# Performance work log

Hardware: AMD Instinct MI355X
Metric: run time of the kernel (lower is better)

## Reference

```python
"""Hybrid diffusion / flow-matching backbone: 4 layers over latent tokens with an un-noised context prefix.

Inputs:
  x      (BATCH, SEQ, D_MODEL)      noisy latent tokens on a flattened GRID_W-wide grid
  c      (BATCH, D_MODEL)           per-sample conditioning vector (timestep + pooled condition)
  ctx    (BATCH, CTX_LEN, D_MODEL)  context tokens (same trunk weights, modulated by c_ctx)
  c_ctx  (D_MODEL,)                 learned constant conditioning vector for context tokens
  plus per-layer weights.
Output:
  (BATCH, SEQ, D_MODEL) final-RMSNorm latent stream.

Even layers: one combined input projection feeding parallel head groups of
  multi-head latent attention (low-rank q / kv, decoupled 2-D axial rotary key) and a
  multi-scale centred pooling mixer; outputs concatenated into one output projection.
Odd layers: FNet-style Fourier mixing (real part of 2-D DFT over positions x group channels,
  4 channel groups) followed by a linear map.
Every layer: adaLN-modulated RMSNorm pre-norm, gated residual, squared-ReLU MLP.
"""
import jax, jax.numpy as jnp
from jax import lax

D_MODEL = 2048
BATCH = 4
SEQ = 8192
DEPTH = 4

GRID_W = 64
CTX_LEN = 256
N_MLA_HEADS = 8
Q_RANK = 512
KV_RANK = 256
QK_NOPE = 128
QK_ROPE = 64
V_HEAD = 128
QK_HEAD = QK_NOPE + QK_ROPE
ATTN_SCALE = QK_HEAD ** -0.5
MLA_IN = Q_RANK + KV_RANK + QK_ROPE
MLA_OUT = N_MLA_HEADS * V_HEAD
Q_BLOCK = 128
ROPE_AXIS = QK_ROPE // 2
ROPE_FREQS = ROPE_AXIS // 2
ROPE_THETA = 10000.0
POOL_WIDTH = D_MODEL // 2
POOL_WINDOWS = (2, 4, 8, 16)
POOL_GROUPS = len(POOL_WINDOWS)
POOL_GROUP = POOL_WIDTH // POOL_GROUPS
IN_WIDTH = MLA_IN + POOL_WIDTH
EVEN_MIX_WIDTH = MLA_OUT + POOL_WIDTH
FOURIER_GROUPS = 4
FOURIER_GROUP = D_MODEL // FOURIER_GROUPS
D_FF = 4 * D_MODEL
EPS = 1e-6
N_EVEN = (DEPTH + 1) // 2
N_ODD = DEPTH // 2


def rmsnorm(x, g):
    xf = x.astype(jnp.float32)
    y = xf * lax.rsqrt(jnp.mean(xf * xf, axis=-1, keepdims=True) + EPS)
    return (y * g.astype(jnp.float32)).astype(x.dtype)


def modulate(h, shift, scale):
    return h * (1 + scale) + shift


def axial_rope_tables(n):
    rows = n // GRID_W
    r = jnp.broadcast_to(jnp.arange(rows, dtype=jnp.float32)[:, None], (rows, GRID_W)).reshape(n)
    col = jnp.broadcast_to(jnp.arange(GRID_W, dtype=jnp.float32)[None, :], (rows, GRID_W)).reshape(n)
    inv = ROPE_THETA ** (-2.0 * jnp.arange(ROPE_FREQS, dtype=jnp.float32) / ROPE_AXIS)
    ang = jnp.stack([r[:, None] * inv, col[:, None] * inv], axis=1)
    ang = jnp.broadcast_to(ang[:, :, None, :], (n, 2, 2, ROPE_FREQS)).reshape(n, QK_ROPE)
    return jnp.cos(ang), jnp.sin(ang)


def rotate_half_axial(x):
    xr = x.reshape(x.shape[:-1] + (2, 2, ROPE_FREQS))
    return jnp.concatenate([-xr[..., 1:, :], xr[..., :1, :]], axis=-2).reshape(x.shape)


def apply_rope(x, cos, sin):
    return x * cos + rotate_half_axial(x) * sin


def mla_queries(p, q_norm, w_uq):
    b, n, _ = p.shape
    q = (rmsnorm(p[..., :Q_RANK], q_norm) @ w_uq).reshape(b, n, N_MLA_HEADS, QK_HEAD)
    return q[..., :QK_NOPE], q[..., QK_NOPE:]


def mla_keys(p, kv_norm, w_ukv):
    b, n, _ = p.shape
    kv_lat = p[..., Q_RANK:Q_RANK + KV_RANK]
    k_rope = p[..., Q_RANK + KV_RANK:MLA_IN]
    kv = (rmsnorm(kv_lat, kv_norm) @ w_ukv).reshape(b, n, N_MLA_HEADS, QK_NOPE + V_HEAD)
    return kv[..., :QK_NOPE], k_rope, kv[..., QK_NOPE:]


def attend(qn, qr, kn, kr, v):
    s = jnp.einsum('bqhd,bkhd->bhqk', qn, kn) + jnp.einsum('bqhr,bkr->bhqk', qr, kr)
    p = jax.nn.softmax(s.astype(jnp.float32) * ATTN_SCALE, axis=-1).astype(v.dtype)
    return jnp.einsum('bhqk,bkhd->bqhd', p, v)


def latent_attention(qn, qr, kn, kr, v):
    b, n, h, _ = qn.shape
    nb = n // Q_BLOCK

    def to_blocks(t):
        return jnp.moveaxis(t.reshape((b, nb, Q_BLOCK) + t.shape[2:]), 1, 0)

    out = lax.map(lambda qs: attend(qs[0], qs[1], kn, kr, v), (to_blocks(qn), to_blocks(qr)))
    return jnp.moveaxis(out, 0, 1).reshape(b, n, h * V_HEAD)


def multiscale_pool(u, w_pool, pool_scale):
    b, n, _ = u.shape
    ug = u.reshape(b, n, POOL_GROUPS, POOL_GROUP).astype(jnp.float32)
    cs = jnp.concatenate([jnp.zeros((b, 1, POOL_GROUPS, POOL_GROUP), jnp.float32),
                          jnp.cumsum(ug, axis=1)], axis=1)
    t = jnp.arange(n)
    means = []
    for gi, w in enumerate(POOL_WINDOWS):
        lo = jnp.clip(t - w // 2, 0, n)
        hi = jnp.clip(t + w // 2, 0, n)
        cg = cs[:, :, gi]
        means.append((cg[:, hi] - cg[:, lo]) / (hi - lo).astype(jnp.float32)[None, :, None])
    pooled = (jnp.stack(means, axis=2) - ug).astype(u.dtype)
    y = jnp.einsum('bngc,gcd->bngd', pooled, w_pool)
    return y.reshape(b, n, POOL_WIDTH) * pool_scale


def even_mixer(hx, hc, w_in, q_norm, w_uq, kv_norm, w_ukv, w_pool, pool_scale, w_out, cos, sin, ctx_out):
    px = hx @ w_in
    pc = hc @ w_in
    qn, qr = mla_queries(px, q_norm, w_uq)
    kn, kr, v = mla_keys(px, kv_norm, w_ukv)
    ckn, ckr, cv = mla_keys(pc, kv_norm, w_ukv)
    qr = apply_rope(qr, cos[:, None, :], sin[:, None, :])
    kr = apply_rope(kr, cos, sin)
    kn_all = jnp.concatenate([ckn, kn], axis=1)
    kr_all = jnp.concatenate([ckr, kr], axis=1)
    v_all = jnp.concatenate([cv, v], axis=1)
    attn_x = latent_attention(qn, qr, kn_all, kr_all, v_all)
    pool_x = multiscale_pool(px[..., MLA_IN:], w_pool, pool_scale)
    yx = jnp.concatenate([attn_x, pool_x], axis=-1) @ w_out
    if not ctx_out:
        return yx, None
    b, l, _ = hc.shape
    cqn, cqr = mla_queries(pc, q_norm, w_uq)
    attn_c = attend(cqn, cqr, ckn, ckr, cv).reshape(b, l, MLA_OUT)
    pool_c = multiscale_pool(pc[..., MLA_IN:], w_pool, pool_scale)
    yc = jnp.concatenate([attn_c, pool_c], axis=-1) @ w_out
    return yx, yc


def fourier_mixer(h, w_out):
    b, n, _ = h.shape
    hg = h.astype(jnp.float32).reshape(b, n, FOURIER_GROUPS, FOURIER_GROUP)
    f = jnp.fft.fftn(hg, axes=(1, 3), norm='ortho').real
    return f.reshape(b, n, D_MODEL).astype(h.dtype) @ w_out


def sq_relu_mlp(h, w1, w2):
    return jnp.square(jax.nn.relu(h @ w1)) @ w2


def setup_inputs(seed: int = 0) -> dict:
    key = jax.random.key(seed)
    ks = jax.random.split(key, 20)

    def nrm(k, shape, scale):
        return jax.random.normal(k, shape, jnp.float32) * scale

    return {
        'x': nrm(ks[0], (BATCH, SEQ, D_MODEL), 1.0),
        'c': nrm(ks[1], (BATCH, D_MODEL), 1.0),
        'ctx': nrm(ks[2], (BATCH, CTX_LEN, D_MODEL), 1.0),
        'c_ctx': nrm(ks[3], (D_MODEL,), 1.0),
        'w_mod': nrm(ks[4], (DEPTH, D_MODEL, 6 * D_MODEL), 0.5 * D_MODEL ** -0.5),
        'b_mod': nrm(ks[5], (DEPTH, 6 * D_MODEL), 0.02),
        'norm1': 1.0 + nrm(ks[6], (DEPTH, D_MODEL), 0.05),
        'norm2': 1.0 + nrm(ks[7], (DEPTH, D_MODEL), 0.05),
        'w_in': nrm(ks[8], (N_EVEN, D_MODEL, IN_WIDTH), D_MODEL ** -0.5),
        'q_norm': 1.0 + nrm(ks[9], (N_EVEN, Q_RANK), 0.05),
        'w_uq': nrm(ks[10], (N_EVEN, Q_RANK, N_MLA_HEADS * QK_HEAD), Q_RANK ** -0.5),
        'kv_norm': 1.0 + nrm(ks[11], (N_EVEN, KV_RANK), 0.05),
        'w_ukv': nrm(ks[12], (N_EVEN, KV_RANK, N_MLA_HEADS * (QK_NOPE + V_HEAD)), KV_RANK ** -0.5),
        'w_pool': nrm(ks[13], (N_EVEN, POOL_GROUPS, POOL_GROUP, POOL_GROUP), POOL_GROUP ** -0.5),
        'pool_scale': 1.0 + nrm(ks[14], (N_EVEN, POOL_WIDTH), 0.1),
        'w_out_even': nrm(ks[15], (N_EVEN, EVEN_MIX_WIDTH, D_MODEL), EVEN_MIX_WIDTH ** -0.5),
        'w_out_odd': nrm(ks[16], (N_ODD, D_MODEL, D_MODEL), D_MODEL ** -0.5),
        'w_mlp1': nrm(ks[17], (DEPTH, D_MODEL, D_FF), D_MODEL ** -0.5),
        'w_mlp2': nrm(ks[18], (DEPTH, D_FF, D_MODEL), D_FF ** -0.5),
        'final_norm': 1.0 + nrm(ks[19], (D_MODEL,), 0.05),
    }


def reference(x, c, ctx, c_ctx, w_mod, b_mod, norm1, norm2, w_in, q_norm, w_uq, kv_norm, w_ukv,
              w_pool, pool_scale, w_out_even, w_out_odd, w_mlp1, w_mlp2, final_norm):
    n = x.shape[1]
    cos, sin = axial_rope_tables(n)
    cos = cos.astype(x.dtype)
    sin = sin.astype(x.dtype)
    for l in range(DEPTH):
        last = l == DEPTH - 1
        even = l % 2 == 0
        i = l // 2
        mod_x = (jax.nn.silu(c) @ w_mod[l] + b_mod[l])[:, None, :]
        sh1, sc1, g1, sh2, sc2, g2 = jnp.split(mod_x, 6, axis=-1)
        hx = modulate(rmsnorm(x, norm1[l]), sh1, sc1)
        need_ctx = (not last) or even
        if need_ctx:
            mod_c = jax.nn.silu(c_ctx) @ w_mod[l] + b_mod[l]
            csh1, csc1, cg1, csh2, csc2, cg2 = jnp.split(mod_c, 6, axis=-1)
            hc = modulate(rmsnorm(ctx, norm1[l]), csh1, csc1)
        if even:
            yx, yc = even_mixer(hx, hc, w_in[i], q_norm[i], w_uq[i], kv_norm[i], w_ukv[i],
                                w_pool[i], pool_scale[i], w_out_even[i], cos, sin, not last)
        else:
            yx = fourier_mixer(hx, w_out_odd[i])
            yc = None if last else fourier_mixer(hc, w_out_odd[i])
        x = x + g1 * yx
        x = x + g2 * sq_relu_mlp(modulate(rmsnorm(x, norm2[l]), sh2, sc2), w_mlp1[l], w_mlp2[l])
        if not last:
            ctx = ctx + cg1 * yc
            ctx = ctx + cg2 * sq_relu_mlp(modulate(rmsnorm(ctx, norm2[l]), csh2, csc2),
                                          w_mlp1[l], w_mlp2[l])
    return rmsnorm(x, final_norm)
```

## Files before the change

### kernel.hip

```cpp
#include <hip/hip_runtime.h>
#include <cstdio>
#include <cstdint>

#define LAS __attribute__((address_space(3)))
#define GAS __attribute__((address_space(1)))
typedef unsigned short bf16;
typedef short bf16x8 __attribute__((ext_vector_type(8)));
typedef short s16x4 __attribute__((ext_vector_type(4)));
typedef float f32x2 __attribute__((ext_vector_type(2)));
typedef float f32x4 __attribute__((ext_vector_type(4)));
typedef float f32x16 __attribute__((ext_vector_type(16)));
typedef unsigned u32x2 __attribute__((ext_vector_type(2)));
typedef unsigned u32x4 __attribute__((ext_vector_type(4)));

constexpr int D = 2048, NB = 4, SEQ = 8192, CTXL = 256, DEPTH = 4;
constexpr int TX = NB * SEQ, TC = NB * CTXL, T = TX + TC;
constexpr int NH = 8, QR = 512, KVR = 256, DN = 128, DR = 64, DV = 128, DQK = DN + DR;
constexpr int MLA_IN = QR + KVR + DR, PW = 1024, INW = MLA_IN + PW, INWP = 2048;
constexpr int DFF = 8192, NKEY = SEQ + CTXL, MODW = 6 * D, NMOD = 5;
constexpr float EPS = 1e-6f;
constexpr float ATTN_SCALE = 0.07216878364870322f;

__device__ __forceinline__ unsigned cvt_pk_bf16(float lo, float hi) { unsigned r; asm volatile("v_cvt_pk_bf16_f32 %0, %1, %2" : "=v"(r) : "v"(lo), "v"(hi)); return r; }
__device__ __forceinline__ float bf2f(unsigned short h) { return __builtin_bit_cast(float, (unsigned)h << 16); }
// ... 49 lines not shown
};
struct EpiNormStore {
    static constexpr bool PERM = true;
    bf16* O; long ld; const u64* st; const float* bias; int ldb;
    __device__ __forceinline__ void operator()(const f32x4 (&acc)[2][2][4][2], const Unit& u, int wr, int wc, int fr, int fq) const {
        const long row0 = (long)u.pm * BM + wr * 64 + fr; const int col0 = u.pn * BM + wc * 32 + 8 * fq; const int j = u.pm < 128 ? (u.pm >> 5) : 4;
        f32x4 bv[2][2];
#pragma unroll
        for (int bj = 0; bj < 2; ++bj)
#pragma unroll
            for (int n = 0; n < 2; ++n) bv[bj][n] = *(const f32x4*)(bias + (long)j * ldb + col0 + bj * HALF + 4 * n);
        float rsa[8]; u64 sva[8];
#pragma unroll
        for (int rg = 0; rg < 8; ++rg) sva[rg] = st[row0 + (rg >> 2) * HALF + (rg & 3) * 16];
        __builtin_amdgcn_sched_barrier(0);
#pragma unroll
        for (int rg = 0; rg < 8; ++rg) rsa[rg] = rs_from(sva[rg]);
#pragma unroll
        for (int ai = 0; ai < 2; ++ai)
#pragma unroll
            for (int m = 0; m < 4; ++m) { const long row = row0 + ai * HALF + m * 16; const float rs = rsa[ai * 4 + m]; bf16* rowp = O + row * ld + col0;
#pragma unroll
                for (int bj = 0; bj < 2; ++bj) { const f32x4 v0 = acc[ai][bj][m][0] * rs + bv[bj][0], v1 = acc[ai][bj][m][1] * rs + bv[bj][1];
                    u32x4 w; w.x = cvt_pk_bf16(v0[0], v0[1]); w.y = cvt_pk_bf16(v0[2], v0[3]); w.z = cvt_pk_bf16(v1[0], v1[1]); w.w = cvt_pk_bf16(v1[2], v1[3]);
                    *(u32x4*)(rowp + bj * HALF) = w; } }
    }
};
struct EpiAct {
    static constexpr bool PERM = true;
    bf16* O; const u64* st; const float* bias;
    __device__ __forceinline__ void operator()(const f32x4 (&acc)[2][2][4][2], const Unit& u, int wr, int wc, int fr, int fq) const {
        bf16* base = O + (((long)u.pm * (DFF / 32) + u.pn * 8 + wc) * 256 + wr * 64 + fr) * 32 + 8 * fq;
        const int j = u.pm < 128 ? (u.pm >> 5) : 4; const int col0 = u.pn * BM + wc * 32 + 8 * fq; const long row0 = (long)u.pm * BM + wr * 64 + fr;
        f32x4 bv[2][2];
#pragma unroll
        for (int bj = 0; bj < 2; ++bj)
#pragma unroll
            for (int n = 0; n < 2; ++n) bv[bj][n] = *(const f32x4*)(bias + (long)j * DFF + col0 + bj * HALF + 4 * n);
        float rsa[8]; u64 sva[8];
#pragma unroll
        for (int rg = 0; rg < 8; ++rg) sva[rg] = st[row0 + (rg >> 2) * HALF + (rg & 3) * 16];
        __builtin_amdgcn_sched_barrier(0);
#pragma unroll
        for (int rg = 0; rg < 8; ++rg) rsa[rg] = rs_from(sva[rg]);
#pragma unroll
        for (int ai = 0; ai < 2; ++ai)
#pragma unroll
            for (int m = 0; m < 4; ++m) { const float rs = rsa[ai * 4 + m];
#pragma unroll
                for (int bj = 0; bj < 2; ++bj) { f32x4 v0 = acc[ai][bj][m][0] * rs + bv[bj][0], v1 = acc[ai][bj][m][1] * rs + bv[bj][1];
#pragma unroll
                    for (int e = 0; e < 4; ++e) { const float a = fmaxf(v0[e], 0.f), b = fmaxf(v1[e], 0.f); v0[e] = a * a; v1[e] = b * b; }
                    u32x4 w; w.x = cvt_pk_bf16(v0[0], v0[1]); w.y = cvt_pk_bf16(v0[2], v0[3]); w.z = cvt_pk_bf16(v1[0], v1[1]); w.w = cvt_pk_bf16(v1[2], v1[3]);
                    *(u32x4*)(base + ((long)bj * 4 * 256 + ai * HALF + m * 16) * 32) = w; } }
    }
};
struct EpiKV {
    static constexpr bool PERM = true;
    bf16* KB; bf16* VB;
    __device__ __forceinline__ void operator()(const f32x4 (&acc)[2][2][4][2], const Unit& u, int wr, int wc, int fr, int fq) const {
        const int b = u.pm < 128 ? (u.pm >> 5) : (u.pm - 128); const int key0 = u.pm < 128 ? 256 + (u.pm & 31) * 256 : 0;
        const long kr0 = (long)b * NKEY + key0 + wr * 64 + fr; const int c0 = wc * 32 + 8 * fq;
#pragma unroll
        for (int ai = 0; ai < 2; ++ai)
#pragma unroll
            for (int m = 0; m < 4; ++m) { const long kr = kr0 + ai * HALF + m * 16;
#pragma unroll
                for (int bj = 0; bj < 2; ++bj) { const f32x4 v0 = acc[ai][bj][m][0], v1 = acc[ai][bj][m][1];
                    u32x4 w; w.x = cvt_pk_bf16(v0[0], v0[1]); w.y = cvt_pk_bf16(v0[2], v0[3]); w.z = cvt_pk_bf16(v1[0], v1[1]); w.w = cvt_pk_bf16(v1[2], v1[3]);
                    bf16* p = bj == 0 ? KB + kr * (NH * DQK) + u.pn * DQK + c0 : VB + kr * (NH * DV) + u.pn * DV + c0;
                    *(u32x4*)p = w; } }
    }
};
struct EpiPool {
    static constexpr bool PERM = true;
    bf16* CAT; const float* pscale;
    __device__ __forceinline__ void operator()(const f32x4 (&acc)[2][2][4][2], const Unit& u, int wr, int wc, int fr, int fq) const {
        const long row0 = (long)u.pm * BM + wr * 64 + fr; const int col0 = u.pn * BM + wc * 32 + 8 * fq;
        f32x4 sv[2][2];
#pragma unroll
        for (int bj = 0; bj < 2; ++bj)
#pragma unroll
            for (int n = 0; n < 2; ++n) sv[bj][n] = *(const f32x4*)(pscale + col0 + bj * HALF + 4 * n);
#pragma unroll
        for (int ai = 0; ai < 2; ++ai)
#pragma unroll
            for (int m = 0; m < 4; ++m) { bf16* rowp = CAT + (row0 + ai * HALF + m * 16) * D + PW + col0;
#pragma unroll
                for (int bj = 0; bj < 2; ++bj) { const f32x4 v0 = acc[ai][bj][m][0] * sv[bj][0], v1 = acc[ai][bj][m][1] * sv[bj][1];
                    u32x4 w; w.x = cvt_pk_bf16(v0[0], v0[1]); w.y = cvt_pk_bf16(v0[2], v0[3]); w.z = cvt_pk_bf16(v1[0], v1[1]); w.w = cvt_pk_bf16(v1[2], v1[3]);
                    *(u32x4*)(rowp + bj * HALF) = w; } }
    }
};
struct EpiQ {
    static constexpr bool PERM = false;
    bf16* Q; const f32x2* rope;
    __device__ __forceinline__ void operator()(const f32x4 (&acc)[2][2][4][2], const Unit& u, int wr, int wc, int fr, int fq) const {
        const bool isx = u.pm < 128; const f32x2* __restrict__ rope = this->rope; bf16* __restrict__ Q = this->Q;
#pragma unroll
        for (int ai = 0; ai < 2; ++ai)
#pragma unroll
            for (int m = 0; m < 4; ++m) { const int row = u.pm * BM + ai * HALF + wr * 64 + m * 16 + fr; const int t = row & (SEQ - 1); const int pos0 = t >> 6, pos1 = t & 63;
#pragma unroll
                for (int bj = 0; bj < 2; ++bj) { const int cb = u.pn * BM + bj * HALF + wc * 32; const int dd = cb % DQK;
                    f32x4 v0 = acc[ai][bj][m][0], v1 = acc[ai][bj][m][1];
                    if (dd >= DN && isx) { const int pos = ((dd - DN) >> 5) ? pos1 : pos0; const f32x4* rp = (const f32x4*)(rope + pos * 16 + 4 * fq);
                        const f32x4 r0 = rp[0], r1 = rp[1];
                        const float c[4] = {r0[0], r0[2], r1[0], r1[2]}, s[4] = {r0[1], r0[3], r1[1], r1[3]};
#pragma unroll
                        for (int e = 0; e < 4; ++e) { const float x0 = v0[e], x1 = v1[e]; v0[e] = x0 * c[e] - x1 * s[e]; v1[e] = x1 * c[e] + x0 * s[e]; } }
                    bf16* p = Q + (long)row * (NH * DQK) + cb + 4 * fq;
                    u32x2 w0, w1; w0.x = cvt_pk_bf16(v0[0], v0[1]); w0.y = cvt_pk_bf16(v0[2], v0[3]); w1.x = cvt_pk_bf16(v1[0], v1[1]); w1.y = cvt_pk_bf16(v1[2], v1[3]);
                    *(u32x2*)p = w0; *(u32x2*)(p + 16) = w1; } }
    }
};
struct EpiResid {
    static constexpr bool PERM = false;
    const float* Xin; float* Xout; const float* gate;
    __device__ __forceinline__ void operator()(const f32x4 (&acc)[2][2][4][2], const Unit& u, int wr, int wc, int fr, int fq) const {
        const int j = u.pm < 128 ? (u.pm >> 5) : 4; const float* gp = gate + (long)j * MODW; const int col0 = u.pn * BM + wc * 32 + 4 * fq;
        f32x4 gv[2][2];
#pragma unroll
        for (int bj = 0; bj < 2; ++bj)
#pragma unroll
            for (int n = 0; n < 2; ++n) gv[bj][n] = *(const f32x4*)(gp + col0 + bj * HALF + n * 16);
#pragma unroll
        for (int ai = 0; ai < 2; ++ai)
#pragma unroll
            for (int m = 0; m < 4; ++m) { const long off = ((long)u.pm * BM + ai * HALF + wr * 64 + m * 16 + fr) * D + col0;
#pragma unroll
                for (int bj = 0; bj < 2; ++bj)
#pragma unroll
                    for (int n = 0; n < 2; ++n) { const f32x4 xs = *(const f32x4*)(Xin + off + bj * HALF + n * 16); *(f32x4*)(Xout + off + bj * HALF + n * 16) = xs + gv[bj][n] * acc[ai][bj][m][n]; }
                if (m & 1) asm volatile("" ::: "memory"); }
    }
};

struct EpiResidN {
    static constexpr bool PERM = true;
    const float* Xin; float* Xout; const float* gate; const float* gm; bf16* XG; u64* st;
    int in_tiled, out_tiled;
    __device__ __forceinline__ void operator()(const f32x4 (&acc)[2][2][4][2], const Unit& u, int wr, int wc, int fr, int fq) const {
        const int j = u.pm < 128 ? (u.pm >> 5) : 4; const float* gp = gate + (long)j * MODW; const float* mp = gm + (long)j * D; const int col0 = u.pn * BM + wc * 32 + 8 * fq;
        f32x4 gv[2][2], mv[2][2];
#pragma unroll
        for (int bj = 0; bj < 2; ++bj)
#pragma unroll
            for (int n = 0; n < 2; ++n) { gv[bj][n] = *(const f32x4*)(gp + col0 + bj * HALF + n * 4); mv[bj][n] = st ? *(const f32x4*)(mp + col0 + bj * HALF + n * 4) : (f32x4){0.f, 0.f, 0.f, 0.f}; }
        const long rowb = (long)u.pm * BM + wr * 64 + fr;
        const long tb16 = (((long)(u.pm * 8 + u.pn) * 8 + (wr * 4 + wc)) * 1024 + (fq * 16 + fr)) * 8;
        const bf16* XTi = (const bf16*)Xin; bf16* XTo = (bf16*)Xout;
        f32x4 xr[3][2][2];
#define ER_LOAD(rg, slot) do { if (in_tiled) { _Pragma("unroll") for (int bj = 0; bj < 2; ++bj) { const u32x4 w_ = *(const u32x4*)(XTi + tb16 + (rg) * 1024 + bj * 512); \
                xr[slot][bj][0] = (f32x4){bflo(w_.x), bfhi(w_.x), bflo(w_.y), bfhi(w_.y)}; xr[slot][bj][1] = (f32x4){bflo(w_.z), bfhi(w_.z), bflo(w_.w), bfhi(w_.w)}; } } \
            else { const long off_ = (rowb + ((rg) >> 2) * HALF + ((rg) & 3) * 16) * D + col0; \
                _Pragma("unroll") for (int bj = 0; bj < 2; ++bj) _Pragma("unroll") for (int n = 0; n < 2; ++n) xr[slot][bj][n] = *(const f32x4*)(Xin + off_ + bj * HALF + n * 4); } } while (0)
        ER_LOAD(0, 0); ER_LOAD(1, 1);
#pragma unroll
        for (int rg = 0; rg < 8; ++rg) { const int ai = rg >> 2, m = rg & 3, sl = rg % 3;
            if (rg + 2 < 8) ER_LOAD(rg + 2, (rg + 2) % 3);
            const long row = rowb + ai * HALF + m * 16; const long off = row * D + col0; float ss = 0.f;
#pragma unroll
            for (int bj = 0; bj < 2; ++bj) { f32x4 xs[2];
#pragma unroll
                for (int n = 0; n < 2; ++n) { xs[n] = xr[sl][bj][n] + gv[bj][n] * acc[ai][bj][m][n]; ss += (xs[n][0] * xs[n][0] + xs[n][1] * xs[n][1]) + (xs[n][2] * xs[n][2] + xs[n][3] * xs[n][3]); }
                if (out_tiled) { u32x4 w; w.x = cvt_pk_bf16(xs[0][0], xs[0][1]); w.y = cvt_pk_bf16(xs[0][2], xs[0][3]); w.z = cvt_pk_bf16(xs[1][0], xs[1][1]); w.w = cvt_pk_bf16(xs[1][2], xs[1][3]);
                    *(u32x4*)(XTo + tb16 + rg * 1024 + bj * 512) = w; }
                else { *(f32x4*)(Xout + off + bj * HALF) = xs[0]; *(f32x4*)(Xout + off + bj * HALF + 4) = xs[1]; }
                if (st) { const f32x4 h0 = xs[0] * mv[bj][0], h1 = xs[1] * mv[bj][1]; u32x4 w; w.x = cvt_pk_bf16(h0[0], h0[1]); w.y = cvt_pk_bf16(h0[2], h0[3]); w.z = cvt_pk_bf16(h1[0], h1[1]); w.w = cvt_pk_bf16(h1[2], h1[3]);
                    *(u32x4*)(XG + off + bj * HALF) = w; } }
            if (st) { ss += __shfl_xor(ss, 16); ss += __shfl_xor(ss, 32);
                if (fq == 0) __hip_atomic_fetch_add(st + row, (u64)(ss * SS_FIX), __ATOMIC_RELAXED, __HIP_MEMORY_SCOPE_AGENT); }
        }
#undef ER_LOAD
    }
};
struct EpiPartF32 {
    static constexpr bool PERM = false;
    float* O;
    __device__ __forceinline__ void operator()(const f32x4 (&acc)[2][2][4][2], const Unit& u, int wr, int wc, int fr, int fq) const {
        const int col0 = u.pn * BM + wc * 32 + 4 * fq;
#pragma unroll
        for (int ai = 0; ai < 2; ++ai)
#pragma unroll
            for (int m = 0; m < 4; ++m) { float* rowp = O + ((long)u.pm * BM + ai * HALF + wr * 64 + m * 16 + fr) * D + col0;
#pragma unroll
                for (int bj = 0; bj < 2; ++bj)
#pragma unroll
                    for (int n = 0; n < 2; ++n) *(f32x4*)(rowp + bj * HALF + n * 16) = acc[ai][bj][m][n]; }
    }
};
struct MapSplitK {
    const char* A; const char* B; long a_tile, b_tile; long ka, kb;
    __device__ __forceinline__ int total() const { return 256; }
    __device__ __forceinline__ void get(int L, Unit& u) const { const int sp = L >> 5, pmc = (L >> 3) & 3, pn = L & 7;
        u.a = A + (long)(128 + pmc) * a_tile + sp * ka; u.b = B + (long)pn * b_tile + sp * kb; u.pm = sp * 4 + pmc; u.pn = pn; }
};

struct EpiYt {
    static constexpr bool PERM = true;
    bf16* Yt; const u64* st; const float* bias;
    __device__ __forceinline__ void operator()(const f32x4 (&acc)[2][2][4][2], const Unit& u, int wr, int wc, int fr, int fq) const {
        const int pmr = u.pm & 3, g = (u.pm >> 2) & 3, b = u.pm >> 4, ri = pmr >> 1; const int mr0 = (pmr & 1) * 256 + wr * 64 + fr; const int m0 = g * 512 + mr0;
        const float* bp = bias + (b * 4 + g) * 1024 + ri * 512 + mr0;
        float rsv[2][8]; u64 svv[2][8];
#pragma unroll
        for (int bj = 0; bj < 2; ++bj)
#pragma unroll
            for (int e = 0; e < 8; ++e) svv[bj][e] = st[(long)b * SEQ + (8 * fq + e) * 256 + u.pn * 8 + bj * 4 + wc];
        __builtin_amdgcn_sched_barrier(0);
#pragma unroll
        for (int bj = 0; bj < 2; ++bj)
#pragma unroll
            for (int e = 0; e < 8; ++e) rsv[bj][e] = rs_from(svv[bj][e]);
        float bsa[8];
#pragma unroll
        for (int rg = 0; rg < 8; ++rg) bsa[rg] = bp[(rg >> 2) * HALF + (rg & 3) * 16];
#pragma unroll
        for (int ai = 0; ai < 2; ++ai)
#pragma unroll
// ... 564 lines not shown
#pragma unroll
                  for (int u4 = 0; u4 < 4; ++u4) { const f32x4 s = *(const LAS f32x4*)(sl + j * D + kc * 64 + kk + 4 * u4); acc[j] += w[4 * u4] * s.x + w[4 * u4 + 1] * s.y + w[4 * u4 + 2] * s.z + w[4 * u4 + 3] * s.w; } }
#pragma unroll
          for (int j = 0; j < NMOD; ++j) *(f32x4*)(PART + (((size_t)kc * DEPTH + l) * NMOD + j) * MODW + n) = acc[j]; } }
    { const PF F = PFV(); LAS float* scr = (LAS float*)(F.lds + F.wave * SCR_PER_WAVE);
      constexpr int NIT = 2 * (32 * 58) + 2 * (8 * 48) + 2 * (4 * 64) + 8 * (4 * 8) + 2 * (32 * 64) + 2 * (32 * 64) + 4 * (32 * 256) + 4 * (128 * 64);
      for (int it = F.gw; it < NIT; it += F.NGW) { int r = it;
          if (transpose_group(r, KIN(I_WIN), (size_t)D * INW, D, INW, (bf16*)(ws + WS_WIN), (size_t)INWP * D, D, 2, scr, F.lane)) continue;
          if (transpose_group(r, KIN(I_WUQ), (size_t)QR * NH * DQK, QR, NH * DQK, (bf16*)(ws + WS_WUQ), (size_t)NH * DQK * QR, QR, 2, scr, F.lane)) continue;
          if (transpose_group(r, KIN(I_WUKV), (size_t)KVR * NH * 256, KVR, NH * 256, (bf16*)(ws + WS_WUKV), (size_t)NH * 256 * KVR, KVR, 2, scr, F.lane)) continue;
          if (transpose_group(r, KIN(I_WPOOL), (size_t)256 * 256, 256, 256, (bf16*)(ws + WS_WPOOL), (size_t)256 * 256, 256, 8, scr, F.lane)) continue;
          if (transpose_group(r, KIN(I_WOE), (size_t)D * D, D, D, (bf16*)(ws + WS_WOE), (size_t)D * D, D, 2, scr, F.lane)) continue;
          if (transpose_group(r, KIN(I_WOO), (size_t)D * D, D, D, (bf16*)(ws + WS_WOO), (size_t)D * D, D, 2, scr, F.lane)) continue;
          if (transpose_group(r, KIN(I_W1), (size_t)D * DFF, D, DFF, (bf16*)(ws + WS_W1), (size_t)DFF * D, D, 4, scr, F.lane)) continue;
          transpose_group(r, KIN(I_W2), (size_t)DFF * D, DFF, D, (bf16*)(ws + WS_W2), (size_t)D * DFF, DFF, 4, scr, F.lane); } }
    { const PF F = PFV(); const int gt = F.gt, NGT = F.NGT; constexpr int PADV = (INWP - INW) * D * 2 / 16;
      for (int i = gt; i < 2 * PADV; i += NGT) { const int li = i / PADV, p = i % PADV; *(u32x4*)(ws + WS_WIN + (size_t)li * INWP * D * 2 + (size_t)INW * D * 2 + (size_t)p * 16) = (u32x4){0u, 0u, 0u, 0u}; } }
    { const PF F = PFV(); const int gt = F.gt, NGT = F.NGT;
    for (int i = gt; i < 128 * 16; i += NGT) { const int pos = i >> 4, f = i & 15; const float inv = powf(10000.0f, -2.0f * (float)f / 32.0f); const float ang = (float)pos * inv; ((f32x2*)(ws + WS_ROPE))[i] = (f32x2){cosf(ang), sinf(ang)}; } }
    { const PF F = PFV(); const int gt = F.gt, NGT = F.NGT;
    for (int i = gt; i < 1024 * 512; i += NGT) { const int row = i >> 9, c = i & 511, ri = row >> 9, m = row & 511; float sn, cs; sincospif((float)((c * m) & 511) * (1.0f / 256.0f), &sn, &cs);
        const float v = (ri ? -sn : cs) * 0.04419417382415922f; ((bf16*)(ws + WS_BC))[i] = (bf16)(cvt_pk_bf16(v, 0.f) & 0xffffu); } }
    { const PF F = PFV(); const int gt = F.gt, NGT = F.NGT;
    for (int i = gt; i < 256 * 512; i += NGT) { const int k = i >> 9, col = i & 511, ri = col >> 8, j = col & 255; float sn, cs; sincospif((float)((j * k) & 255) * (1.0f / 128.0f), &sn, &cs);
        const float v = (ri ? sn : cs) * 0.0625f; ((bf16*)(ws + WS_WC))[i] = (bf16)(cvt_pk_bf16(v, 0.f) & 0xffffu); } }
    { const PF F = PFV(); const int gt = F.gt, NGT = F.NGT;
    for (int i = gt; i < 256 * 256; i += NGT) { const int c = i >> 8, kk = i & 255, k1 = c >> 3, ro = (c >> 2) & 1, js = c & 3, js2 = kk >> 6, ri = (kk >> 5) & 1, j1 = kk & 31; float sn, cs; sincospif((float)((j1 * k1) & 31) * (1.0f / 16.0f), &sn, &cs);
        float v = (ro == ri) ? cs : (ro == 0 ? sn : -sn); v = (js == js2) ? v * 0.17677669529663687f : 0.f; ((bf16*)(ws + WS_W1BD))[i] = (bf16)(cvt_pk_bf16(v, 0.f) & 0xffffu); } }
#undef PFV
}
__device__ __forceinline__ void mod_reduce(const Ctx& F0) {
    const LaneV F = lane_view(F0); unsigned char* ws; { GAS unsigned char* p_ = (GAS unsigned char*)KARG()->ws; asm volatile("" : "+s"(p_)); ws = (unsigned char*)p_; }
    const float* PART = (const float*)(ws + WS_PART); float* MOD = (float*)(ws + WS_MOD); float* GM = (float*)(ws + WS_GM); const float* bm = KIN(I_BMOD);
    for (int i = F0.vcu * 512 + F.tid; i < DEPTH * NMOD * MODW / 4; i += F0.G * 512) { const int e = i * 4, l = e / (NMOD * MODW), j = (e / MODW) % NMOD, n = e % MODW;
        f32x4 a = *(const f32x4*)(bm + (size_t)l * MODW + n);
        for (int kc = 0; kc < 32; ++kc) a += *(const f32x4*)(PART + (size_t)kc * DEPTH * NMOD * MODW + e);
        *(f32x4*)(MOD + e) = a;
        const int chunk = n / D, c = n % D;
        if (chunk == 1 || chunk == 4) { const int which = chunk == 4; const f32x4 g = *(const f32x4*)((which ? KIN(I_NORM2) : KIN(I_NORM1)) + (size_t)l * D + c);
            *(f32x4*)(GM + (((size_t)l * 2 + which) * NMOD + j) * D + c) = g * (a + 1.0f); } }
}
__device__ __forceinline__ void bias_rows(const Ctx& F0) {
    const LaneV F = lane_view(F0); unsigned char* ws; { GAS unsigned char* p_ = (GAS unsigned char*)KARG()->ws; asm volatile("" : "+s"(p_)); ws = (unsigned char*)p_; }
    const float* MOD = (const float*)(ws + WS_MOD); LAS float* shl = (LAS float*)F0.lds;
    for (int set = 0; set < 8; ++set) {
        const bf16* wbase; const float* sh; float* out; int nrows, ostride;
        if (set < 2) { const int li = set; wbase = (const bf16*)(ws + WS_WIN) + (size_t)li * INWP * D; sh = MOD + (size_t)(2 * li) * NMOD * MODW; out = (float*)(ws + WS_BIASP) + (size_t)li * NMOD * INWP; nrows = INWP; ostride = INWP; }
        else if (set < 6) { const int l = set - 2; wbase = (const bf16*)(ws + WS_W1) + (size_t)l * DFF * D; sh = MOD + (size_t)l * NMOD * MODW + 3 * D; out = (float*)(ws + WS_BIASA) + (size_t)l * NMOD * DFF; nrows = DFF; ostride = DFF; }
        else { const int li = set - 6; wbase = (const bf16*)(ws + WS_BC); sh = MOD + (size_t)(2 * li + 1) * NMOD * MODW; out = (float*)(ws + WS_BIASF) + (size_t)li * NMOD * 4096; nrows = 4096; ostride = 4096; }
        __syncthreads();
        for (int i = F.tid; i < NMOD * D / 4; i += 512) { const int j = i / (D / 4), c = (i % (D / 4)) * 4; *(LAS f32x4*)(shl + j * D + c) = *(const f32x4*)(sh + (size_t)j * MODW + c); }
        __syncthreads();
        if (set < 6) {
            for (int n0 = F.gw; n0 < nrows; n0 += 4 * F0.NGW) { u32x4 w[4][4];
#pragma unroll
                for (int i = 0; i < 4; ++i) { const int n = n0 + i * F0.NGW; if (n < nrows) { const bf16* wrow = wbase + (size_t)n * D + 8 * F.lane;
#pragma unroll
                    for (int q = 0; q < 4; ++q) w[i][q] = *(const u32x4*)(wrow + 512 * q); } }
                __builtin_amdgcn_sched_barrier(0);
#pragma unroll
                for (int i = 0; i < 4; ++i) { const int n = n0 + i * F0.NGW; if (n < nrows) {
                    float acc[NMOD];
#pragma unroll
                    for (int j = 0; j < NMOD; ++j) acc[j] = 0.f;
#pragma unroll
                    for (int q = 0; q < 4; ++q) { const float wv[8] = {bflo(w[i][q].x), bfhi(w[i][q].x), bflo(w[i][q].y), bfhi(w[i][q].y), bflo(w[i][q].z), bfhi(w[i][q].z), bflo(w[i][q].w), bfhi(w[i][q].w)};
#pragma unroll
                        for (int j = 0; j < NMOD; ++j) { const f32x4 s0 = *(const LAS f32x4*)(shl + j * D + 8 * F.lane + 512 * q), s1 = *(const LAS f32x4*)(shl + j * D + 8 * F.lane + 512 * q + 4);
                            acc[j] += (wv[0] * s0.x + wv[1] * s0.y) + (wv[2] * s0.z + wv[3] * s0.w) + (wv[4] * s1.x + wv[5] * s1.y) + (wv[6] * s1.z + wv[7] * s1.w); } }
#pragma unroll
                    for (int j = 0; j < NMOD; ++j) { const float t = wave_sum(acc[j]); if (F.lane == 0) out[(size_t)j * ostride + n] = t; } } }
                __builtin_amdgcn_sched_barrier(0); }
        } else {
            for (int n0 = F.gw; n0 < nrows; n0 += 4 * F0.NGW) { u32x4 w[4];
#pragma unroll
                for (int i = 0; i < 4; ++i) { const int n = n0 + i * F0.NGW; if (n < nrows) w[i] = *(const u32x4*)(wbase + (size_t)(n & 1023) * 512 + 8 * F.lane); }
                __builtin_amdgcn_sched_barrier(0);
#pragma unroll
                for (int i = 0; i < 4; ++i) { const int n = n0 + i * F0.NGW; if (n < nrows) { const int g = n >> 10;
                    const float wv[8] = {bflo(w[i].x), bfhi(w[i].x), bflo(w[i].y), bfhi(w[i].y), bflo(w[i].z), bfhi(w[i].z), bflo(w[i].w), bfhi(w[i].w)};
#pragma unroll
                    for (int j = 0; j < NMOD; ++j) { const f32x4 s0 = *(const LAS f32x4*)(shl + j * D + g * 512 + 8 * F.lane), s1 = *(const LAS f32x4*)(shl + j * D + g * 512 + 8 * F.lane + 4);
                        float a = (wv[0] * s0.x + wv[1] * s0.y) + (wv[2] * s0.z + wv[3] * s0.w) + (wv[4] * s1.x + wv[5] * s1.y) + (wv[6] * s1.z + wv[7] * s1.w);
                        a = wave_sum(a); if (F.lane == 0) out[(size_t)j * ostride + n] = a; } } }
                __builtin_amdgcn_sched_barrier(0); }
        }
    }
    __syncthreads();
}
struct MapPool {
    const char* A; const char* B; int nM;
    __device__ __forceinline__ int total() const { return nM * 4; }
    __device__ __forceinline__ void get(int L, pg8::Unit& u) const { const int pm = L >> 2, g = L & 3; u.pm = pm; u.pn = g; u.a = A + (size_t)pm * 256 * (PW * 2) + g * 512; u.b = B + (size_t)g * 256 * 256 * 2; }
};
struct MapF1 {
    const char* Bc; const char* H;
    __device__ __forceinline__ int total() const { return NB * 4 * 32 * 4; }
    __device__ __forceinline__ void get(int L, pg8::Unit& u) const { const int pmr = L & 3, jt = (L >> 2) & 31, g = (L >> 7) & 3, b = L >> 9;
        u.a = Bc + (size_t)pmr * 256 * 1024; u.b = H + ((size_t)b * SEQ + jt * 8) * (D * 2) + g * 1024; u.pm = (b * 4 + g) * 4 + pmr; u.pn = jt; }
};
struct MapYTC {
    const char* Bc; const char* H;
    __device__ __forceinline__ int total() const { return NB * 4 * 4; }
    __device__ __forceinline__ void get(int L, pg8::Unit& u) const { const int pmr = L & 3, g = (L >> 2) & 3, b = L >> 4;
        u.a = Bc + (size_t)pmr * 256 * 1024; u.b = H + ((size_t)TX + b * CTXL) * (D * 2) + g * 1024; u.pm = b * 8 + g * 2 + (pmr & 1); u.pn = pmr >> 1; }
};
struct MapF3 {
    const char* WC; const char* G;
    __device__ __forceinline__ int total() const { return NB * 32 * 8; }
    __device__ __forceinline__ void get(int L, pg8::Unit& u) const { const int pn = L & 7, bk = L >> 3; u.a = WC; u.b = G + ((size_t)bk * D + pn * 256) * 1024; u.pm = bk; u.pn = pn; }
};
struct MapFC {
    const char* WC; const char* YTC;
    __device__ __forceinline__ int total() const { return NB * 8; }
    __device__ __forceinline__ void get(int L, pg8::Unit& u) const { const int b = L >> 3, pn = L & 7; u.a = WC; u.b = YTC + ((size_t)b * D + pn * 256) * 1024; u.pm = 128 + b; u.pn = pn; }
};

__global__ void __launch_bounds__(512, 2) fwd(Args args) {
    extern __shared__ __attribute__((aligned(16))) unsigned char lds_raw[];
    Ctx F; F.lds = (LAS unsigned char*)lds_raw;
    F.G = gridDim.x; { const int bx = blockIdx.x; F.vcu = (F.G % 8 == 0) ? (bx % 8) * (F.G / 8) + bx / 8 : bx; }
    F.NGW = F.G * 8;
    for (int u = threadIdx.x; u < (LDS_BYTES - LDSCTL_OFF) / 4; u += 512) ((LAS unsigned*)(F.lds + LDSCTL_OFF))[u] = 0u;
    __syncthreads();
    volatile LAS unsigned* MISC = (volatile LAS unsigned*)(F.lds + MISC_OFF);
    (void)xcd_barrier_post((unsigned*)(args.ws + WS_CTL) + CW_BAR, MISC + 8);
#define bx ({ int b_ = (int)blockIdx.x; asm volatile("" : "+s"(b_)); b_; })
#define WSL() ({ GAS unsigned char* p_ = (GAS unsigned char*)KARG()->ws; asm volatile("" : "+s"(p_)); (unsigned char*)p_; })
#define GRID_BAR() do { XcdBarrier b_; b_.bar = (unsigned*)(WSL() + WS_CTL) + CW_BAR; b_.x = xb_xcc_id(); b_.st = (volatile LAS unsigned*)(F.lds + MISC_OFF) + 8; xcd_barrier(b_); } while (0)
#define ROT(k) ({ int c_ = bx + F.G - (k); c_ = (F.G > (k) && F.G % 8 == 0) ? (c_ >= F.G ? c_ - F.G : c_) : bx; c_; })
#define XP(w) ((float*)((w) + WS_X))
#define HP(w) ((bf16*)((w) + WS_H))
#define CATP(w) ((bf16*)((w) + WS_CAT))
#define MODP(w, l) ((const float*)((w) + WS_MOD) + (size_t)(l) * NMOD * MODW)
#define STP(w, l, which) ((u64*)((w) + WS_STATS) + (size_t)((l) * 2 + (which)) * T)
#define GMP(w, l, which) ((const float*)((w) + WS_GM) + (size_t)((l) * 2 + (which)) * NMOD * D)

    prologue(F);
    GRID_BAR();
    mod_reduce(F);
    GRID_BAR();
    bias_rows(F);
    { unsigned char* ws = WSL(); prep_rows(F, KIN(I_X), KIN(I_CTX), 0, T, GMP(ws, 0, 0), HP(ws), STP(ws, 0, 0), nullptr, nullptr, nullptr); }
    GRID_BAR();

    for (int l = 0; l < DEPTH; ++l) {
        const bool even = (l & 1) == 0; const int li = l >> 1;
        const bool ctx_in = l <= 2, ctx_out = l <= 1;
        const int Min = ctx_in ? T : TX, nMin = Min / 256, Mout = ctx_out ? T : TX, nMout = Mout / 256;
        if (even) {
            {
                unsigned char* ws = WSL();
                pg8::Strided<pg8::MapStd> S{{(const char*)HP(ws), (const char*)(ws + WS_WIN + (size_t)li * INWP * D * 2), 256l * D * 2, 256l * D * 2, nMin, INWP / 256}, F.G, bx};
                pg8::gemm_phase(F.lds, pg8::Geo{D, D * 2, D * 2}, S, pg8::EpiNormStore{(bf16*)(ws + WS_P), INWP, STP(ws, l, 0), (const float*)(ws + WS_BIASP) + (size_t)li * NMOD * INWP, INWP});
            }
            GRID_BAR();
            { unsigned char* ws = WSL();
              mid_rows(F, (const bf16*)(ws + WS_P), Min, KIN(I_QNORM) + (size_t)li * QR, KIN(I_KVNORM) + (size_t)li * KVR, (const f32x2*)(ws + WS_ROPE), (bf16*)(ws + WS_QN), (bf16*)(ws + WS_KVN), (bf16*)(ws + WS_KB), (bf16*)(ws + WS_POOLED)); }
            GRID_BAR();
            {
                unsigned char* ws = WSL();
                pg8::Strided<pg8::MapStd> S{{(const char*)(ws + WS_QN), (const char*)(ws + WS_WUQ + (size_t)li * NH * DQK * QR * 2), 256l * QR * 2, 256l * QR * 2, nMout, NH * DQK / 256}, F.G, bx};
                pg8::gemm_phase(F.lds, pg8::Geo{QR, QR * 2, QR * 2}, S, pg8::EpiQ{(bf16*)(ws + WS_Q), (const f32x2*)(ws + WS_ROPE)});
            }
            {
                unsigned char* ws = WSL();
                pg8::Strided<pg8::MapStd> S{{(const char*)(ws + WS_KVN), (const char*)(ws + WS_WUKV + (size_t)li * NH * 256 * KVR * 2), 256l * KVR * 2, 256l * KVR * 2, nMin, NH}, F.G, ROT(32)};
                pg8::gemm_phase(F.lds, pg8::Geo{KVR, KVR * 2, KVR * 2}, S, pg8::EpiKV{(bf16*)(ws + WS_KB), (bf16*)(ws + WS_VB)});
            }
            {
                unsigned char* ws = WSL();
                pg8::Strided<MapPool> S{{(const char*)(ws + WS_POOLED), (const char*)(ws + WS_WPOOL + (size_t)li * 4 * 256 * 256 * 2), nMout}, F.G, ROT(64)};
                pg8::gemm_phase(F.lds, pg8::Geo{256, PW * 2, 256 * 2}, S, pg8::EpiPool{CATP(ws), KIN(I_PSCALE) + (size_t)li * PW});
            }
            GRID_BAR();
            {
                unsigned char* ws = WSL();
                const bf16* Q = (const bf16*)(ws + WS_Q); const bf16* KB = (const bf16*)(ws + WS_KB); const bf16* VB = (const bf16*)(ws + WS_VB); bf16* CAT = CATP(ws);
                const int nun = ctx_out ? 1024 + 32 : 1024;
                for (int i = 0;; ++i) { const int id = i * F.G + F.vcu; if (id >= nun) break;
                    int row0, b, h, seq;
                    if (id < 1024) { const int bh = id >> 5, qb = id & 31; b = bh >> 3; h = bh & 7; row0 = b * SEQ + qb * 256; seq = NKEY; }
                    else { const int c = id - 1024; b = c >> 3; h = c & 7; row0 = TX + b * CTXL; seq = CTXL; }
                    att::attn_unit(Q + (size_t)row0 * (NH * DQK) + h * DQK, KB + (size_t)b * NKEY * (NH * DQK) + h * DQK, VB + (size_t)b * NKEY * (NH * DV) + h * DV,
                                   CAT + (size_t)row0 * D + h * DV, seq, (LAS char*)F.lds); }
            }
            GRID_BAR();
        } else {
            {
                unsigned char* ws = WSL();
                pg8::Strided<MapF1> S{{(const char*)(ws + WS_BC), (const char*)HP(ws)}, F.G, bx};
                pg8::gemm_phase<pg8::EpiYt, pg8::Strided<MapF1>, true, true>(F.lds, pg8::Geo{512, 1024, D * 2}, S, pg8::EpiYt{(bf16*)(ws + WS_YT), STP(ws, l, 0), (const float*)(ws + WS_BIASF) + (size_t)li * NMOD * 4096});
            }
            if (ctx_out) {
                unsigned char* ws = WSL();
                pg8::Strided<MapYTC> S{{(const char*)(ws + WS_BC), (const char*)HP(ws)}, F.G, bx};
                pg8::gemm_phase(F.lds, pg8::Geo{512, 1024, D * 2}, S, pg8::EpiYtc{(bf16*)(ws + WS_YTC), STP(ws, l, 0), (const float*)(ws + WS_BIASF) + (size_t)li * NMOD * 4096});
            }
            GRID_BAR();
            {
                unsigned char* ws = WSL();
                pg8::Strided<pg8::MapStd> S{{(const char*)(ws + WS_YT), (const char*)(ws + WS_W1BD), 256l * 512, 0l, NB * D * 64 / 256, 1}, F.G, bx};
                pg8::gemm_phase(F.lds, pg8::Geo{256, 512, 512}, S, pg8::EpiF2{(bf16*)(ws + WS_G)});
            }
            GRID_BAR();
            {
                unsigned char* ws = WSL();
                pg8::Strided<MapF3> S{{(const char*)(ws + WS_WC), (const char*)(ws + WS_G)}, F.G, bx};
                pg8::gemm_phase(F.lds, pg8::Geo{512, 1024, 1024}, S, pg8::EpiF3{CATP(ws)});
            }
            if (ctx_out) {
                unsigned char* ws = WSL();
                pg8::Strided<MapFC> S{{(const char*)(ws + WS_WC), (const char*)(ws + WS_YTC)}, F.G, bx};
                pg8::gemm_phase(F.lds, pg8::Geo{2 * CTXL, 2 * CTXL * 2, 2 * CTXL * 2}, S, pg8::EpiStore<0>{CATP(ws), D});
            }
            GRID_BAR();
        }
        {
            unsigned char* ws = WSL();
            const char* Wo = even ? (const char*)(ws + WS_WOE + (size_t)li * D * D * 2) : (const char*)(ws + WS_WOO + (size_t)li * D * D * 2);
            pg8::Strided<pg8::MapStd> S{{(const char*)CATP(ws), Wo, 256l * D * 2, 256l * D * 2, TX / 256, D / 256}, F.G, bx};
            pg8::gemm_phase(F.lds, pg8::Geo{D, D * 2, D * 2}, S, pg8::EpiResidN{l == 0 ? KIN(I_X) : XP(ws), XP(ws), MODP(ws, l) + 2 * D, GMP(ws, l, 1), HP(ws), STP(ws, l, 1), l != 0, 1});
        }
        if (ctx_out) {
            unsigned char* ws = WSL();
// ... 57 lines not shown
```

Before: 13.55 ms.

## Use nontemporal loads/stores in MLP and residual epilogues; simplify mod GEMV; drop block rotation

Several unrelated changes are made at once. The MLP-hidden epilogue and the tiled residual epilogue now use nontemporal stores and loads, so the streamed activations are less likely to evict reused data from cache. The modulation GEMV loop drops its 4-row batched prefetch in favour of a simple one-row-per-iteration loop. The KV and pool GEMM phases now map work by plain block index instead of a rotated offset, which changes how those phases overlap with preceding work. The nontemporal hints may hurt if the data is re-read soon, and removing the prefetch batching may expose more load latency.

```diff
diff --git a/kernel.hip b/kernel.hip
--- a/kernel.hip
+++ b/kernel.hip
@@ -125,7 +125,7 @@
 #pragma unroll
                     for (int e = 0; e < 4; ++e) { const float a = fmaxf(v0[e], 0.f), b = fmaxf(v1[e], 0.f); v0[e] = a * a; v1[e] = b * b; }
                     u32x4 w; w.x = cvt_pk_bf16(v0[0], v0[1]); w.y = cvt_pk_bf16(v0[2], v0[3]); w.z = cvt_pk_bf16(v1[0], v1[1]); w.w = cvt_pk_bf16(v1[2], v1[3]);
-                    *(u32x4*)(base + ((long)bj * 4 * 256 + ai * HALF + m * 16) * 32) = w; } }
+                    __builtin_nontemporal_store(w, (u32x4*)(base + ((long)bj * 4 * 256 + ai * HALF + m * 16) * 32)); } }
     }
 };
 struct EpiKV {
@@ -224,7 +224,7 @@
         const long tb16 = (((long)(u.pm * 8 + u.pn) * 8 + (wr * 4 + wc)) * 1024 + (fq * 16 + fr)) * 8;
         const bf16* XTi = (const bf16*)Xin; bf16* XTo = (bf16*)Xout;
         f32x4 xr[3][2][2];
-#define ER_LOAD(rg, slot) do { if (in_tiled) { _Pragma("unroll") for (int bj = 0; bj < 2; ++bj) { const u32x4 w_ = *(const u32x4*)(XTi + tb16 + (rg) * 1024 + bj * 512); \
+#define ER_LOAD(rg, slot) do { if (in_tiled) { _Pragma("unroll") for (int bj = 0; bj < 2; ++bj) { const u32x4 w_ = __builtin_nontemporal_load((const u32x4*)(XTi + tb16 + (rg) * 1024 + bj * 512)); \
                 xr[slot][bj][0] = (f32x4){bflo(w_.x), bfhi(w_.x), bflo(w_.y), bfhi(w_.y)}; xr[slot][bj][1] = (f32x4){bflo(w_.z), bfhi(w_.z), bflo(w_.w), bfhi(w_.w)}; } } \
             else { const long off_ = (rowb + ((rg) >> 2) * HALF + ((rg) & 3) * 16) * D + col0; \
                 _Pragma("unroll") for (int bj = 0; bj < 2; ++bj) _Pragma("unroll") for (int n = 0; n < 2; ++n) xr[slot][bj][n] = *(const f32x4*)(Xin + off_ + bj * HALF + n * 4); } } while (0)
@@ -238,7 +238,7 @@
 #pragma unroll
                 for (int n = 0; n < 2; ++n) { xs[n] = xr[sl][bj][n] + gv[bj][n] * acc[ai][bj][m][n]; ss += (xs[n][0] * xs[n][0] + xs[n][1] * xs[n][1]) + (xs[n][2] * xs[n][2] + xs[n][3] * xs[n][3]); }
                 if (out_tiled) { u32x4 w; w.x = cvt_pk_bf16(xs[0][0], xs[0][1]); w.y = cvt_pk_bf16(xs[0][2], xs[0][3]); w.z = cvt_pk_bf16(xs[1][0], xs[1][1]); w.w = cvt_pk_bf16(xs[1][2], xs[1][3]);
-                    *(u32x4*)(XTo + tb16 + rg * 1024 + bj * 512) = w; }
+                    __builtin_nontemporal_store(w, (u32x4*)(XTo + tb16 + rg * 1024 + bj * 512)); }
                 else { *(f32x4*)(Xout + off + bj * HALF) = xs[0]; *(f32x4*)(Xout + off + bj * HALF + 4) = xs[1]; }
                 if (st) { const f32x4 h0 = xs[0] * mv[bj][0], h1 = xs[1] * mv[bj][1]; u32x4 w; w.x = cvt_pk_bf16(h0[0], h0[1]); w.y = cvt_pk_bf16(h0[2], h0[3]); w.z = cvt_pk_bf16(h1[0], h1[1]); w.w = cvt_pk_bf16(h1[2], h1[3]);
                     *(u32x4*)(XG + off + bj * HALF) = w; } }
@@ -909,38 +909,26 @@
         for (int i = F.tid; i < NMOD * D / 4; i += 512) { const int j = i / (D / 4), c = (i % (D / 4)) * 4; *(LAS f32x4*)(shl + j * D + c) = *(const f32x4*)(sh + (size_t)j * MODW + c); }
         __syncthreads();
         if (set < 6) {
-            for (int n0 = F.gw; n0 < nrows; n0 += 4 * F0.NGW) { u32x4 w[4][4];
-#pragma unroll
-                for (int i = 0; i < 4; ++i) { const int n = n0 + i * F0.NGW; if (n < nrows) { const bf16* wrow = wbase + (size_t)n * D + 8 * F.lane;
-#pragma unroll
-                    for (int q = 0; q < 4; ++q) w[i][q] = *(const u32x4*)(wrow + 512 * q); } }
-                __builtin_amdgcn_sched_barrier(0);
-#pragma unroll
-                for (int i = 0; i < 4; ++i) { const int n = n0 + i * F0.NGW; if (n < nrows) {
-                    float acc[NMOD];
-#pragma unroll
-                    for (int j = 0; j < NMOD; ++j) acc[j] = 0.f;
-#pragma unroll
-                    for (int q = 0; q < 4; ++q) { const float wv[8] = {bflo(w[i][q].x), bfhi(w[i][q].x), bflo(w[i][q].y), bfhi(w[i][q].y), bflo(w[i][q].z), bfhi(w[i][q].z), bflo(w[i][q].w), bfhi(w[i][q].w)};
-#pragma unroll
-                        for (int j = 0; j < NMOD; ++j) { const f32x4 s0 = *(const LAS f32x4*)(shl + j * D + 8 * F.lane + 512 * q), s1 = *(const LAS f32x4*)(shl + j * D + 8 * F.lane + 512 * q + 4);
-                            acc[j] += (wv[0] * s0.x + wv[1] * s0.y) + (wv[2] * s0.z + wv[3] * s0.w) + (wv[4] * s1.x + wv[5] * s1.y) + (wv[6] * s1.z + wv[7] * s1.w); } }
-#pragma unroll
-                    for (int j = 0; j < NMOD; ++j) { const float t = wave_sum(acc[j]); if (F.lane == 0) out[(size_t)j * ostride + n] = t; } } }
-                __builtin_amdgcn_sched_barrier(0); }
+            for (int n = F.gw; n < nrows; n += F0.NGW) { const bf16* wrow = wbase + (size_t)n * D + 8 * F.lane; u32x4 w[4];
+#pragma unroll
+                for (int q = 0; q < 4; ++q) w[q] = *(const u32x4*)(wrow + 512 * q);
+                float acc[NMOD];
+#pragma unroll
+                for (int j = 0; j < NMOD; ++j) acc[j] = 0.f;
+#pragma unroll
+                for (int q = 0; q < 4; ++q) { const float wv[8] = {bflo(w[q].x), bfhi(w[q].x), bflo(w[q].y), bfhi(w[q].y), bflo(w[q].z), bfhi(w[q].z), bflo(w[q].w), bfhi(w[q].w)};
+#pragma unroll
+                    for (int j = 0; j < NMOD; ++j) { const f32x4 s0 = *(const LAS f32x4*)(shl + j * D + 8 * F.lane + 512 * q), s1 = *(const LAS f32x4*)(shl + j * D + 8 * F.lane + 512 * q + 4);
+                        acc[j] += (wv[0] * s0.x + wv[1] * s0.y) + (wv[2] * s0.z + wv[3] * s0.w) + (wv[4] * s1.x + wv[5] * s1.y) + (wv[6] * s1.z + wv[7] * s1.w); } }
+#pragma unroll
+                for (int j = 0; j < NMOD; ++j) { const float t = wave_sum(acc[j]); if (F.lane == 0) out[(size_t)j * ostride + n] = t; } }
         } else {
-            for (int n0 = F.gw; n0 < nrows; n0 += 4 * F0.NGW) { u32x4 w[4];
-#pragma unroll
-                for (int i = 0; i < 4; ++i) { const int n = n0 + i * F0.NGW; if (n < nrows) w[i] = *(const u32x4*)(wbase + (size_t)(n & 1023) * 512 + 8 * F.lane); }
-                __builtin_amdgcn_sched_barrier(0);
-#pragma unroll
-                for (int i = 0; i < 4; ++i) { const int n = n0 + i * F0.NGW; if (n < nrows) { const int g = n >> 10;
-                    const float wv[8] = {bflo(w[i].x), bfhi(w[i].x), bflo(w[i].y), bfhi(w[i].y), bflo(w[i].z), bfhi(w[i].z), bflo(w[i].w), bfhi(w[i].w)};
-#pragma unroll
-                    for (int j = 0; j < NMOD; ++j) { const f32x4 s0 = *(const LAS f32x4*)(shl + j * D + g * 512 + 8 * F.lane), s1 = *(const LAS f32x4*)(shl + j * D + g * 512 + 8 * F.lane + 4);
-                        float a = (wv[0] * s0.x + wv[1] * s0.y) + (wv[2] * s0.z + wv[3] * s0.w) + (wv[4] * s1.x + wv[5] * s1.y) + (wv[6] * s1.z + wv[7] * s1.w);
-                        a = wave_sum(a); if (F.lane == 0) out[(size_t)j * ostride + n] = a; } } }
-                __builtin_amdgcn_sched_barrier(0); }
+            for (int n = F.gw; n < nrows; n += F0.NGW) { const int g = n >> 10, row = n & 1023; const u32x4 w = *(const u32x4*)(wbase + (size_t)row * 512 + 8 * F.lane);
+                const float wv[8] = {bflo(w.x), bfhi(w.x), bflo(w.y), bfhi(w.y), bflo(w.z), bfhi(w.z), bflo(w.w), bfhi(w.w)};
+#pragma unroll
+                for (int j = 0; j < NMOD; ++j) { const f32x4 s0 = *(const LAS f32x4*)(shl + j * D + g * 512 + 8 * F.lane), s1 = *(const LAS f32x4*)(shl + j * D + g * 512 + 8 * F.lane + 4);
+                    float a = (wv[0] * s0.x + wv[1] * s0.y) + (wv[2] * s0.z + wv[3] * s0.w) + (wv[4] * s1.x + wv[5] * s1.y) + (wv[6] * s1.z + wv[7] * s1.w);
+                    a = wave_sum(a); if (F.lane == 0) out[(size_t)j * ostride + n] = a; } }
         }
     }
     __syncthreads();
@@ -985,7 +973,6 @@
 #define bx ({ int b_ = (int)blockIdx.x; asm volatile("" : "+s"(b_)); b_; })
 #define WSL() ({ GAS unsigned char* p_ = (GAS unsigned char*)KARG()->ws; asm volatile("" : "+s"(p_)); (unsigned char*)p_; })
 #define GRID_BAR() do { XcdBarrier b_; b_.bar = (unsigned*)(WSL() + WS_CTL) + CW_BAR; b_.x = xb_xcc_id(); b_.st = (volatile LAS unsigned*)(F.lds + MISC_OFF) + 8; xcd_barrier(b_); } while (0)
-#define ROT(k) ({ int c_ = bx + F.G - (k); c_ = (F.G > (k) && F.G % 8 == 0) ? (c_ >= F.G ? c_ - F.G : c_) : bx; c_; })
 #define XP(w) ((float*)((w) + WS_X))
 #define HP(w) ((bf16*)((w) + WS_H))
 #define CATP(w) ((bf16*)((w) + WS_CAT))
@@ -1022,12 +1009,12 @@
             }
             {
                 unsigned char* ws = WSL();
-                pg8::Strided<pg8::MapStd> S{{(const char*)(ws + WS_KVN), (const char*)(ws + WS_WUKV + (size_t)li * NH * 256 * KVR * 2), 256l * KVR * 2, 256l * KVR * 2, nMin, NH}, F.G, ROT(32)};
+                pg8::Strided<pg8::MapStd> S{{(const char*)(ws + WS_KVN), (const char*)(ws + WS_WUKV + (size_t)li * NH * 256 * KVR * 2), 256l * KVR * 2, 256l * KVR * 2, nMin, NH}, F.G, bx};
                 pg8::gemm_phase(F.lds, pg8::Geo{KVR, KVR * 2, KVR * 2}, S, pg8::EpiKV{(bf16*)(ws + WS_KB), (bf16*)(ws + WS_VB)});
             }
             {
                 unsigned char* ws = WSL();
-                pg8::Strided<MapPool> S{{(const char*)(ws + WS_POOLED), (const char*)(ws + WS_WPOOL + (size_t)li * 4 * 256 * 256 * 2), nMout}, F.G, ROT(64)};
+                pg8::Strided<MapPool> S{{(const char*)(ws + WS_POOLED), (const char*)(ws + WS_WPOOL + (size_t)li * 4 * 256 * 256 * 2), nMout}, F.G, bx};
                 pg8::gemm_phase(F.lds, pg8::Geo{256, PW * 2, 256 * 2}, S, pg8::EpiPool{CATP(ws), KIN(I_PSCALE) + (size_t)li * PW});
             }
             GRID_BAR();
```

Result: no change. 13.49 ms (-0.5%).
